# Optimization experiments

Measured on AMD Instinct MI355X. Metric: run time of the kernel, lower is better.

The kernel has to match this reference:

```python
"""Hybrid decoder trunk: macaron SwiGLU FFNs around a Hymba-style parallel-head-group token mixer.

Each layer (pre-RMSNorm, plain residual adds):
  x = x + 1/2 * SwiGLU_1(RMSNorm(x))
  x = x + W_out [ PoolMixer(A) | ForgettingAttention(B) | ConformerConv(C) ](RMSNorm(x) @ W_in)
  x = x + 1/2 * SwiGLU_2(RMSNorm(x))
followed by one final RMSNorm.

Inputs : x (BATCH, SEQ, D_MODEL) float32 plus per-layer parameters stacked on a leading DEPTH axis.
Output : (BATCH, SEQ, D_MODEL) float32.
All token mixers are causal (position t reads positions <= t).
"""
import math
import jax, jax.numpy as jnp
from jax import lax

D_MODEL = 1024
BATCH = 4
SEQ = 8192
DEPTH = 2

D_MIX = D_MODEL
D_FF = 2816
NORM_EPS = 1e-6

POOL_WINDOWS = (2, 4, 8, 16)
POOL_GROUPS = len(POOL_WINDOWS)
POOL_GROUP_DIM = 64
POOL_WIDTH = POOL_GROUPS * POOL_GROUP_DIM

ATTN_HEADS = 8
HEAD_DIM = 64
ATTN_WIDTH = ATTN_HEADS * HEAD_DIM
Q_BLOCK = 128

CONV_WIDTH_CH = D_MIX - POOL_WIDTH - ATTN_WIDTH
CONV_KERNEL = 31

IN_COLS = POOL_WIDTH + 3 * ATTN_WIDTH + ATTN_HEADS + 2 * CONV_WIDTH_CH


def rms_norm(x, g):
    x32 = x.astype(jnp.float32)
    y = x32 * lax.rsqrt(jnp.mean(x32 * x32, axis=-1, keepdims=True) + NORM_EPS)
    return (y * g.astype(jnp.float32)).astype(x.dtype)


def layer_norm(x, g, b):
    x32 = x.astype(jnp.float32)
    mu = jnp.mean(x32, axis=-1, keepdims=True)
    xc = x32 - mu
    var = jnp.mean(xc * xc, axis=-1, keepdims=True)
    y = xc * lax.rsqrt(var + NORM_EPS)
    return (y * g.astype(jnp.float32) + b.astype(jnp.float32)).astype(x.dtype)


def swiglu(h, w_gate, w_up, w_down):
    return (jax.nn.silu(h @ w_gate) * (h @ w_up)) @ w_down


def causal_window_mean(u, w):
    """Trailing mean over the last w positions (fewer at the start), cumulative-sum form. u: (B,S,C)."""
    S = u.shape[1]
    u32 = u.astype(jnp.float32)
    cs = jnp.cumsum(u32, axis=1)
    lagged = jnp.pad(cs, ((0, 0), (w, 0), (0, 0)))[:, :S]
    count = jnp.minimum(jnp.arange(S) + 1, w).astype(jnp.float32)
    return ((cs - lagged) / count[None, :, None]).astype(u.dtype)


def pool_mixer(u, pool_w, pool_scale):
    """u: (B,S,POOL_WIDTH) -> (B,S,POOL_WIDTH). Group g: mean over trailing window w_g minus token, per-group linear, per-channel scale."""
    B, S, _ = u.shape
    ug = u.reshape(B, S, POOL_GROUPS, POOL_GROUP_DIM)
    pooled = jnp.stack(
        [causal_window_mean(ug[:, :, g], w) - ug[:, :, g] for g, w in enumerate(POOL_WINDOWS)],
        axis=2)
    mixed = jnp.einsum('bsgc,gcd->bsgd', pooled, pool_w)
    return mixed.reshape(B, S, POOL_WIDTH) * pool_scale


def forgetting_attention(q, k, v, z_f, forget_bias):
    """q,k,v: (B,S,H,Dh); z_f: (B,S,H) forget-gate logits. logit[t,s] = q.k/sqrt(d) + F[t] - F[s], F = cumsum log f."""
    B, S, H, Dh = q.shape
    n_blk = S // Q_BLOCK
    scale = 1.0 / math.sqrt(Dh)
    log_f = jax.nn.log_sigmoid(z_f.astype(jnp.float32) + forget_bias.astype(jnp.float32))
    F = jnp.cumsum(log_f, axis=1).transpose(0, 2, 1)
    qh = q.transpose(0, 2, 1, 3)
    kh = k.transpose(0, 2, 1, 3)
    vh = v.transpose(0, 2, 1, 3)
    q_blocks = qh.reshape(B, H, n_blk, Q_BLOCK, Dh).transpose(2, 0, 1, 3, 4)
    F_blocks = F.reshape(B, H, n_blk, Q_BLOCK).transpose(2, 0, 1, 3)
    k_pos = jnp.arange(S)

    def one_block(args):
        q_i, F_i, i = args
        s = jnp.einsum('bhqd,bhkd->bhqk', q_i, kh).astype(jnp.float32) * scale
        s = s + F_i[..., None] - F[:, :, None, :]
        q_pos = i * Q_BLOCK + jnp.arange(Q_BLOCK)
        mask = k_pos[None, :] <= q_pos[:, None]
        s = jnp.where(mask[None, None], s, -jnp.inf)
        p = jax.nn.softmax(s, axis=-1)
        return jnp.einsum('bhqk,bhkd->bhqd', p.astype(vh.dtype), vh)

    out = lax.map(one_block, (q_blocks, F_blocks, jnp.arange(n_blk)))
    return out.transpose(1, 0, 3, 2, 4).reshape(B, S, H * Dh)


def conformer_conv(h_glu, conv_w, conv_b, ln_g, ln_b):
    """h_glu: (B,S,2C) pointwise-projected input. GLU -> causal depthwise conv (31) -> LayerNorm -> swish.
    The closing pointwise projection is the C-rows of the shared output projection."""
    a, g = jnp.split(h_glu, 2, axis=-1)
    u = a * jax.nn.sigmoid(g)
    y = lax.conv_general_dilated(
        u, conv_w[:, None, :].astype(u.dtype), window_strides=(1,),
        padding=[(CONV_KERNEL - 1, 0)], dimension_numbers=('NWC', 'WIO', 'NWC'),
        feature_group_count=CONV_WIDTH_CH) + conv_b
    return jax.nn.silu(layer_norm(y, ln_g, ln_b))


def token_mixer(h, w_in, pool_w, pool_scale, forget_bias, conv_w, conv_b, conv_ln_g, conv_ln_b, w_out):
    B, S, _ = h.shape
    p = h @ w_in
    o = 0
    u_pool = p[..., o:o + POOL_WIDTH]; o += POOL_WIDTH
    q = p[..., o:o + ATTN_WIDTH]; o += ATTN_WIDTH
    k = p[..., o:o + ATTN_WIDTH]; o += ATTN_WIDTH
    v = p[..., o:o + ATTN_WIDTH]; o += ATTN_WIDTH
    z_f = p[..., o:o + ATTN_HEADS]; o += ATTN_HEADS
    h_glu = p[..., o:o + 2 * CONV_WIDTH_CH]
    shp = (B, S, ATTN_HEADS, HEAD_DIM)
    y_a = pool_mixer(u_pool, pool_w, pool_scale)
    y_b = forgetting_attention(q.reshape(shp), k.reshape(shp), v.reshape(shp), z_f, forget_bias)
    y_c = conformer_conv(h_glu, conv_w, conv_b, conv_ln_g, conv_ln_b)
    return jnp.concatenate([y_a, y_b, y_c], axis=-1) @ w_out


def setup_inputs(seed: int = 0) -> dict:
    key = jax.random.key(seed)
    ks = jax.random.split(key, 24)

    def nrm(k, shape, scale):
        return jax.random.normal(k, shape, jnp.float32) * scale

    def gain(k, shape):
        return 1.0 + 0.02 * jax.random.normal(k, shape, jnp.float32)

    L = DEPTH
    return {
        "x": nrm(ks[0], (BATCH, SEQ, D_MODEL), 1.0),
        "ffn1_norm": gain(ks[1], (L, D_MODEL)),
        "ffn1_w_gate": nrm(ks[2], (L, D_MODEL, D_FF), D_MODEL ** -0.5),
        "ffn1_w_up": nrm(ks[3], (L, D_MODEL, D_FF), D_MODEL ** -0.5),
        "ffn1_w_down": nrm(ks[4], (L, D_FF, D_MODEL), D_FF ** -0.5),
        "mix_norm": gain(ks[5], (L, D_MODEL)),
        "w_in": nrm(ks[6], (L, D_MODEL, IN_COLS), D_MODEL ** -0.5),
        "pool_w": nrm(ks[7], (L, POOL_GROUPS, POOL_GROUP_DIM, POOL_GROUP_DIM), POOL_GROUP_DIM ** -0.5),
        "pool_scale": gain(ks[8], (L, POOL_WIDTH)),
        "forget_bias": 2.0 + 0.1 * jax.random.normal(ks[9], (L, ATTN_HEADS), jnp.float32),
        "conv_w": nrm(ks[10], (L, CONV_KERNEL, CONV_WIDTH_CH), CONV_KERNEL ** -0.5),
        "conv_b": nrm(ks[11], (L, CONV_WIDTH_CH), 0.02),
        "conv_ln_g": gain(ks[12], (L, CONV_WIDTH_CH)),
        "conv_ln_b": nrm(ks[13], (L, CONV_WIDTH_CH), 0.02),
        "w_out": nrm(ks[14], (L, D_MIX, D_MODEL), D_MIX ** -0.5),
        "ffn2_norm": gain(ks[15], (L, D_MODEL)),
        "ffn2_w_gate": nrm(ks[16], (L, D_MODEL, D_FF), D_MODEL ** -0.5),
        "ffn2_w_up": nrm(ks[17], (L, D_MODEL, D_FF), D_MODEL ** -0.5),
        "ffn2_w_down": nrm(ks[18], (L, D_FF, D_MODEL), D_FF ** -0.5),
        "final_norm": gain(ks[19], (D_MODEL,)),
    }


def reference(x, ffn1_norm, ffn1_w_gate, ffn1_w_up, ffn1_w_down, mix_norm, w_in, pool_w, pool_scale,
              forget_bias, conv_w, conv_b, conv_ln_g, conv_ln_b, w_out, ffn2_norm, ffn2_w_gate,
              ffn2_w_up, ffn2_w_down, final_norm):
    for l in range(DEPTH):
        x = x + 0.5 * swiglu(rms_norm(x, ffn1_norm[l]), ffn1_w_gate[l], ffn1_w_up[l], ffn1_w_down[l])
        x = x + token_mixer(rms_norm(x, mix_norm[l]), w_in[l], pool_w[l], pool_scale[l], forget_bias[l],
                            conv_w[l], conv_b[l], conv_ln_g[l], conv_ln_b[l], w_out[l])
        x = x + 0.5 * swiglu(rms_norm(x, ffn2_norm[l]), ffn2_w_gate[l], ffn2_w_up[l], ffn2_w_down[l])
    return rms_norm(x, final_norm)
```

## Files before the change

### kernel.hip

```cpp
#include <hip/hip_runtime.h>
#include <hip/hip_cooperative_groups.h>
#include <hip/hip_bf16.h>
#include <cstdio>
#include <cstdint>
#include <cmath>
namespace cg = cooperative_groups;
namespace pg8 {
#define PG8_LAS __attribute__((address_space(3)))
typedef unsigned short bf16_t;
typedef short bf16x8 __attribute__((ext_vector_type(8)));
typedef float f32x4 __attribute__((ext_vector_type(4)));
typedef unsigned u32x4 __attribute__((ext_vector_type(4)));
constexpr int BM = 256, BK = 64, HALF = 128, HTB = HALF * BK * 2  , STAGE_BYTES = 8 * HTB, NXCD = 8, WGM = 8;

__host__ __device__ __forceinline__ int lds_byte(int r, int c) { const int st = (r >> 4) * 2 + (c >> 5), rr = r & 15, cc = c & 31, ob = rr * 64 + cc * 2; return st * 1024 + (ob ^ (((ob >> 9) & 1) << 5)); }
__host__ __device__ __forceinline__ void stage_rc(int b, int& R, int& C) { const int st = b / 1024, sb = b % 1024, swz = sb ^ (((sb >> 9) & 1) << 5); R = (st >> 1) * 16 + swz / 64; C = (st & 1) * 32 + (swz % 64) / 2; }
__host__ __device__ __forceinline__ int perm32(int rho) { const int n = rho >> 4, i = rho & 15; return 8 * (i >> 2) + 4 * n + (i & 3); }

struct Unit { int pm, pn; };
struct Gemm { const bf16_t* A; const bf16_t* Bt; int M, N, K; };

struct StaticOrder {
    int nM, nN, nwg, G, c;
    __host__ __device__ void init(int M, int N, int G_, int c_) { nM = M / BM; nN = N / BM; nwg = nM * nN; G = G_; c = c_; }
    __host__ __device__ bool next(int i, Unit& u) const {
        const long L = (long)i * G + c; if (L >= nwg) return false;
        int wgid = (int)L; { const int q = nwg / NXCD, r = nwg % NXCD, xcd = wgid % NXCD, off = wgid / NXCD; wgid = (xcd < r ? xcd * (q + 1) : r * (q + 1) + (xcd - r) * q) + off; }
        const int nig = WGM * nN, gid = wgid / nig, fm = gid * WGM, gsz = (nM - fm) < WGM ? (nM - fm) : WGM;
        u.pm = fm + ((wgid % nig) % gsz); u.pn = (wgid % nig) / gsz; return true;
    }
    __device__ __forceinline__ void a_ready(const Unit&) const {}
    __device__ __forceinline__ void done(const Unit&) const {}
};

__device__ __forceinline__ unsigned cvt_pk_bf16(float lo, float hi) { unsigned r; asm volatile("v_cvt_pk_bf16_f32 %0, %1, %2" : "=v"(r) : "v"(lo), "v"(hi)); return r; }
typedef float f32x2 __attribute__((ext_vector_type(2)));
__device__ __forceinline__ float sigm(float x) { return __builtin_amdgcn_rcpf(1.0f + __builtin_amdgcn_exp2f(-1.4426950408889634f * x)); }
__device__ __forceinline__ float row_rinv(const float* SS, int row) {
    const f32x4* p = (const f32x4*)(SS + (size_t)row * 16);
    const f32x4 a = p[0], b = p[1], c = p[2], d = p[3];
    const float s = (((a[0] + a[1]) + (a[2] + a[3])) + ((b[0] + b[1]) + (b[2] + b[3]))) + (((c[0] + c[1]) + (c[2] + c[3])) + ((d[0] + d[1]) + (d[2] + d[3])));
    return 1.0f / sqrtf(s * (1.0f / 1024.0f) + 1e-6f);
}
__device__ __forceinline__ float rinv_of(const PG8_LAS float* rt, const float* SS, int pm, int row) { return rt ? rt[((pm >> 3) & 3) * 256 + (row & 255)] : row_rinv(SS, row); }
struct EpiGLU {
    static constexpr bool PERM = true, AFTER_DRAIN = false;
    bf16_t* H; int ldh; const float* SS; const PG8_LAS float* rt;
    __device__ __forceinline__ void operator()(const f32x4 (&acc)[2][2][4][2], const Unit& u, int wr, int wc, int fr, int fq) const {
        const int row0 = u.pm * BM + wr * 64 + fr, col0 = u.pn * HALF + wc * 32 + 8 * fq;
#pragma unroll
        for (int ai = 0; ai < 2; ++ai)
#pragma unroll
            for (int m = 0; m < 4; ++m) { const int row = row0 + ai * HALF + m * 16; const float ri = rinv_of(rt, SS, u.pm, row);
                u32x4 w; unsigned ww[4];
#pragma unroll
                for (int n = 0; n < 2; ++n) { const f32x4 g = acc[ai][0][m][n] * ri, up = acc[ai][1][m][n] * ri; const f32x4 t = g * (-1.4426950408889634f); f32x4 e, r;
#pragma unroll
                    for (int i = 0; i < 4; ++i) e[i] = __builtin_amdgcn_exp2f(t[i]);
                    e = e + 1.0f;
#pragma unroll
                    for (int i = 0; i < 4; ++i) r[i] = __builtin_amdgcn_rcpf(e[i]);
                    const f32x4 hv = (g * up) * r;
                    ww[2 * n] = cvt_pk_bf16(hv[0], hv[1]); ww[2 * n + 1] = cvt_pk_bf16(hv[2], hv[3]); }
                w.x = ww[0]; w.y = ww[1]; w.z = ww[2]; w.w = ww[3];
                __builtin_nontemporal_store(w, (u32x4*)(H + (size_t)row * ldh + col0));
                if (m & 1) asm volatile("" ::: "memory"); }
    }
};
struct EpiRes {
    static constexpr bool PERM = false, AFTER_DRAIN = false;
    const float* base; float* out; bf16_t* xb; float* SS; float scale;
    __device__ __forceinline__ void operator()(const f32x4 (&acc)[2][2][4][2], const Unit& u, int wr, int wc, int fr, int fq) const {
        typedef unsigned u32x2v __attribute__((ext_vector_type(2)));
        const int col0 = u.pn * BM + wc * 32 + 4 * fq;
#pragma unroll
        for (int ai = 0; ai < 2; ++ai)
#pragma unroll
            for (int m = 0; m < 4; ++m) { const int row = u.pm * BM + ai * HALF + wr * 64 + m * 16 + fr; const size_t off = (size_t)row * 1024 + col0; float s = 0.f;
#pragma unroll
                for (int bj = 0; bj < 2; ++bj)
#pragma unroll
                    for (int n = 0; n < 2; ++n) { const f32x4 bs = *(const f32x4*)(base + off + bj * HALF + n * 16); const f32x4 o = bs + acc[ai][bj][m][n] * scale;
                        *(f32x4*)(out + off + bj * HALF + n * 16) = o; s += (o[0] * o[0] + o[1] * o[1]) + (o[2] * o[2] + o[3] * o[3]);
                        u32x2v w; w.x = cvt_pk_bf16(o[0], o[1]); w.y = cvt_pk_bf16(o[2], o[3]); *(u32x2v*)(xb + off + bj * HALF + n * 16) = w; }
                s += __shfl_xor(s, 16); s += __shfl_xor(s, 32);
                if (fq == 0) SS[(size_t)row * 16 + 4 * u.pn + wc] = s;
                if (m & 1) asm volatile("" ::: "memory"); }
    }
};
struct EpiWin {
    static constexpr bool PERM = true, AFTER_DRAIN = false;
    bf16_t *UP, *Q, *K, *V, *CU; float* LF2; const float* SS; const float* fb; float qscale; int seq; unsigned* kmax; const PG8_LAS float* rt;
    __device__ __forceinline__ void operator()(const f32x4 (&acc)[2][2][4][2], const Unit& u, int wr, int wc, int fr, int fq) const {
        const int pn = u.pn; const int row0 = u.pm * BM + wr * 64 + fr;
        if (pn <= 6) {
            bf16_t* dst; int ld, colt; float sc = 1.f;
            if (pn == 0) { dst = UP; ld = 256; colt = 0; } else if (pn <= 2) { dst = Q; ld = 512; colt = (pn - 1) * 256; sc = qscale; } else if (pn <= 4) { dst = K; ld = 512; colt = (pn - 3) * 256; } else { dst = V; ld = 512; colt = (pn - 5) * 256; }
            const int col0 = colt + wc * 32 + 8 * fq; const bool isk = (pn == 3 || pn == 4); float hm[2] = {0.f, 0.f};
#pragma unroll
            for (int ai = 0; ai < 2; ++ai)
#pragma unroll
                for (int m = 0; m < 4; ++m) { const int row = row0 + ai * HALF + m * 16; const float ri = rinv_of(rt, SS, u.pm, row) * sc; bf16_t* rowp = dst + (size_t)row * ld + col0;
#pragma unroll
                    for (int bj = 0; bj < 2; ++bj) { const f32x4 v0 = acc[ai][bj][m][0] * ri, v1 = acc[ai][bj][m][1] * ri; u32x4 w;
                        w.x = cvt_pk_bf16(v0[0], v0[1]); w.y = cvt_pk_bf16(v0[2], v0[3]); w.z = cvt_pk_bf16(v1[0], v1[1]); w.w = cvt_pk_bf16(v1[2], v1[3]); *(u32x4*)(rowp + bj * HALF) = w;
                        if (isk) { float q = ((v0[0] * v0[0] + v0[1] * v0[1]) + (v0[2] * v0[2] + v0[3] * v0[3])) + ((v1[0] * v1[0] + v1[1] * v1[1]) + (v1[2] * v1[2] + v1[3] * v1[3]));
                            q += __shfl_xor(q, 16); q += __shfl_xor(q, 32); hm[bj] = __builtin_fmaxf(hm[bj], q); } }
                    if (m & 1) asm volatile("" ::: "memory"); }
            if (isk) {
#pragma unroll
                for (int bj = 0; bj < 2; ++bj) { float q = hm[bj];
#pragma unroll
                    for (int o = 1; o < 16; o <<= 1) q = __builtin_fmaxf(q, __shfl_xor(q, o));
                    if (fr == 0 && fq == 0) __hip_atomic_fetch_max(kmax + ((u.pm * BM) / seq) * 8 + (pn - 3) * 4 + 2 * bj + (wc >> 1), __float_as_uint(q), __ATOMIC_RELAXED, __HIP_MEMORY_SCOPE_AGENT); } }
        } else if (pn <= 8) {
            const int col0 = (pn - 7) * HALF + wc * 32 + 8 * fq;
#pragma unroll
            for (int ai = 0; ai < 2; ++ai)
#pragma unroll
                for (int m = 0; m < 4; ++m) { const int row = row0 + ai * HALF + m * 16; const float ri = rinv_of(rt, SS, u.pm, row); unsigned ww[4];
#pragma unroll
                    for (int n = 0; n < 2; ++n) { const f32x4 a = acc[ai][0][m][n] * ri, g = acc[ai][1][m][n] * ri; f32x4 hv;
#pragma unroll
                        for (int i = 0; i < 4; ++i) hv[i] = a[i] * sigm(g[i]);
                        ww[2 * n] = cvt_pk_bf16(hv[0], hv[1]); ww[2 * n + 1] = cvt_pk_bf16(hv[2], hv[3]); }
                    u32x4 w; w.x = ww[0]; w.y = ww[1]; w.z = ww[2]; w.w = ww[3];
                    *(u32x4*)(CU + (size_t)row * 256 + col0) = w;
                    if (m & 1) asm volatile("" ::: "memory"); }
        } else {
            if (wc == 0 && fq == 0) {
                const f32x4 b0 = *(const f32x4*)(fb), b1 = *(const f32x4*)(fb + 4);
#pragma unroll
                for (int ai = 0; ai < 2; ++ai)
#pragma unroll
                    for (int m = 0; m < 4; ++m) { const int row = row0 + ai * HALF + m * 16; const float ri = rinv_of(rt, SS, u.pm, row); const int b = row / seq, t = row - b * seq;
#pragma unroll
                        for (int n = 0; n < 2; ++n)
#pragma unroll
                            for (int i = 0; i < 4; ++i) { const float y = acc[ai][0][m][n][i] * ri + (n == 0 ? b0[i] : b1[i]);
                                const float e = __builtin_amdgcn_exp2f(-1.4426950408889634f * __builtin_fabsf(y));
                                const float lf2 = -(__builtin_fmaxf(-y, 0.f) * 1.4426950408889634f + __builtin_amdgcn_logf(1.0f + e));
                                LF2[((size_t)(b * 8 + 4 * n + i)) * seq + t] = lf2; } }
            }
        }
    }
};

template <class Epi, class Sched, bool ALIGN_EPI = false, bool SP2 = false>
__device__ __forceinline__ void gemm_phase(PG8_LAS unsigned char* lds, const Gemm g, const Sched& S, const Epi& E) {
    int tid_ = threadIdx.x; asm volatile("" : "+v"(tid_));
    const int tid = tid_, wid = __builtin_amdgcn_readfirstlane(tid >> 6), lane = tid & 63, wr = wid >> 2, wc = wid & 3, fr = lane & 15, fq = lane >> 4;
    const int K = g.K, nt = K / BK;
    unsigned voffA[2], voffB[2];
#pragma unroll
    for (int i = 0; i < 2; ++i) { int R, C; stage_rc(tid * 16 + i * 8192, R, C); const int Rb = Epi::PERM ? ((R & ~31) + perm32(R & 31)) : R;
        voffA[i] = (unsigned)(R * K + C) * 2u; voffB[i] = (unsigned)(Rb * K + C) * 2u; }
    const size_t kstep = (size_t)(BK * 2);
    const size_t hstep = (size_t)HALF * K * 2;
    const size_t tstep = 2 * hstep;
    const unsigned ldsw = (unsigned)wid * 1024u;
    const int aoff = lds_byte(wr * 64 + fr, fq * 8), boff = lds_byte(wc * 32 + fr, fq * 8);
#define PG8_SA(b, h) (((b) * 2 + (h)) * HTB)
#define PG8_SB(b, h) ((4 + (b) * 2 + (h)) * HTB)
#define PG8_STAGE(bufoff, gbase, voff) do { _Pragma("unroll") for (int _i = 0; _i < 2; ++_i) \
        __builtin_amdgcn_global_load_lds((const unsigned*)((const char*)(gbase) + (voff)[_i]), (PG8_LAS unsigned*)(lds + (bufoff) + ldsw + _i * 8192), 16, 0, 0); } while (0)
#define PG8_LDA(dst, b, h) do { _Pragma("unroll") for (int m = 0; m < 4; ++m) _Pragma("unroll") for (int k = 0; k < 2; ++k) dst[m][k] = *(const PG8_LAS bf16x8*)(lds + PG8_SA(b, h) + aoff + m * 2048 + k * 1024); } while (0)
#define PG8_LDB(dst, b, h) do { _Pragma("unroll") for (int n = 0; n < 2; ++n) _Pragma("unroll") for (int k = 0; k < 2; ++k) dst[n][k] = *(const PG8_LAS bf16x8*)(lds + PG8_SB(b, h) + boff + n * 2048 + k * 1024); } while (0)
#define PG8_MMA(ai, bj, At, Bt) do { __builtin_amdgcn_s_setprio(1); _Pragma("unroll") for (int m = 0; m < 4; ++m) _Pragma("unroll") for (int n = 0; n < 2; ++n) _Pragma("unroll") for (int k = 0; k < 2; ++k) \
        acc[ai][bj][m][n] = __builtin_amdgcn_mfma_f32_16x16x32_bf16(Bt[n][k], At[m][k], acc[ai][bj][m][n], 0, 0, 0); __builtin_amdgcn_s_setprio(0); } while (0)
#define PG8_WAIT_V(n) asm volatile("s_waitcnt vmcnt(" #n ")" ::: "memory")
#define PG8_WAIT_L(n) asm volatile("s_waitcnt lgkmcnt(" #n ")" ::: "memory")
#define PG8_BAR __builtin_amdgcn_s_barrier()
#define PG8_SCHED __builtin_amdgcn_sched_barrier(0)
    Unit cur, nxt; int ui = 0;
    if (!S.next(0, cur)) return;
    f32x4 acc[2][2][4][2];
#pragma unroll
    for (int a = 0; a < 2; ++a)
#pragma unroll
        for (int b = 0; b < 2; ++b)
#pragma unroll
            for (int m = 0; m < 4; ++m)
#pragma unroll
                for (int n = 0; n < 2; ++n) acc[a][b][m][n] = (f32x4){0.f, 0.f, 0.f, 0.f};
    bf16x8 At[4][2], B0[2][2], B1[2][2];
    const char* cA = (const char*)g.A + (size_t)cur.pm * tstep; const char* cB = (const char*)g.Bt + (size_t)cur.pn * tstep;
    S.a_ready(cur);
    if constexpr (SP2) {
        PG8_STAGE(PG8_SB(0, 0), cB, voffB); PG8_STAGE(PG8_SB(0, 1), cB + hstep, voffB); PG8_STAGE(PG8_SA(0, 0), cA, voffA); PG8_STAGE(PG8_SA(0, 1), cA + hstep, voffA);
        if (wr == 1) PG8_BAR;
        PG8_WAIT_V(2); PG8_BAR;
        PG8_STAGE(PG8_SB(1, 0), cB + kstep, voffB); PG8_STAGE(PG8_SA(1, 0), cA + kstep, voffA); PG8_STAGE(PG8_SB(1, 1), cB + hstep + kstep, voffB);
        PG8_WAIT_V(6); PG8_BAR;
    } else {
        PG8_STAGE(PG8_SB(0, 0), cB, voffB); PG8_STAGE(PG8_SA(0, 0), cA, voffA); PG8_STAGE(PG8_SB(0, 1), cB + hstep, voffB); PG8_STAGE(PG8_SA(0, 1), cA + hstep, voffA);
        if (wr == 1) PG8_BAR;
        PG8_WAIT_V(4); PG8_BAR;
        PG8_STAGE(PG8_SB(1, 0), cB + kstep, voffB); PG8_STAGE(PG8_SA(1, 0), cA + kstep, voffA); PG8_STAGE(PG8_SB(1, 1), cB + hstep + kstep, voffB);
        PG8_WAIT_V(6); PG8_BAR;
    }
    for (;;) {
        const bool has_next = S.next(ui + 1, nxt);
        const char* nA = has_next ? (const char*)g.A + (size_t)nxt.pm * tstep : cA; const char* nB = has_next ? (const char*)g.Bt + (size_t)nxt.pn * tstep : cB;
        for (int t = 0; t < nt; t += 2) {
            const bool last = (t == nt - 2);
            const char* a1 = cA + (size_t)(t + 1) * kstep;
            const char* a2 = last ? nA : cA + (size_t)(t + 2) * kstep; const char* b2 = last ? nB : cB + (size_t)(t + 2) * kstep;
            const char* a3 = a2 + kstep; const char* b3 = b2 + kstep;
            if (last && has_next) S.a_ready(nxt);
            if constexpr (SP2) {
            PG8_LDB(B0, 0, 0); PG8_LDB(B1, 0, 1); PG8_SCHED; PG8_LDA(At, 0, 0); PG8_STAGE(PG8_SA(1, 1), a1 + hstep, voffA);
            PG8_WAIT_V(8); PG8_WAIT_L(0); PG8_BAR; PG8_MMA(0, 0, At, B0); PG8_MMA(0, 1, At, B1); PG8_BAR; PG8_SCHED;
            PG8_LDA(At, 0, 1); PG8_STAGE(PG8_SB(0, 0), b2, voffB); PG8_STAGE(PG8_SB(0, 1), b2 + hstep, voffB); PG8_STAGE(PG8_SA(0, 0), a2, voffA);
            PG8_WAIT_V(8); PG8_WAIT_L(0); PG8_BAR; PG8_MMA(1, 0, At, B0); PG8_MMA(1, 1, At, B1); PG8_BAR; PG8_SCHED;
            PG8_LDB(B0, 1, 0); PG8_LDB(B1, 1, 1); PG8_SCHED; PG8_LDA(At, 1, 0); PG8_STAGE(PG8_SA(0, 1), a2 + hstep, voffA);
            PG8_WAIT_V(8); PG8_WAIT_L(0); PG8_BAR; PG8_MMA(0, 0, At, B0); PG8_MMA(0, 1, At, B1); PG8_BAR; PG8_SCHED;
            PG8_LDA(At, 1, 1); PG8_STAGE(PG8_SB(1, 0), b3, voffB); PG8_STAGE(PG8_SB(1, 1), b3 + hstep, voffB); PG8_STAGE(PG8_SA(1, 0), a3, voffA);
            PG8_WAIT_V(8); PG8_WAIT_L(0); PG8_BAR; PG8_MMA(1, 0, At, B0); PG8_MMA(1, 1, At, B1); PG8_BAR; PG8_SCHED;
            } else {
            PG8_LDB(B0, 0, 0); PG8_SCHED; PG8_LDA(At, 0, 0); PG8_STAGE(PG8_SA(1, 1), a1 + hstep, voffA);
            PG8_WAIT_L(8); PG8_BAR; PG8_WAIT_L(0); PG8_MMA(0, 0, At, B0); PG8_BAR; PG8_SCHED;
            PG8_LDB(B1, 0, 1); PG8_STAGE(PG8_SB(0, 0), b2, voffB);
            PG8_BAR; PG8_WAIT_L(0); PG8_MMA(0, 1, At, B1); PG8_BAR;
            PG8_LDA(At, 0, 1); PG8_STAGE(PG8_SA(0, 0), a2, voffA);
            PG8_BAR; PG8_WAIT_L(0); PG8_MMA(1, 0, At, B0); PG8_BAR; PG8_SCHED;
            PG8_STAGE(PG8_SB(0, 1), b2 + hstep, voffB);
            PG8_WAIT_V(6); PG8_BAR; PG8_MMA(1, 1, At, B1); PG8_BAR;
            PG8_LDB(B0, 1, 0); PG8_SCHED; PG8_LDA(At, 1, 0); PG8_STAGE(PG8_SA(0, 1), a2 + hstep, voffA);
            PG8_WAIT_L(8); PG8_BAR; PG8_WAIT_L(0); PG8_MMA(0, 0, At, B0); PG8_BAR; PG8_SCHED;
            PG8_LDB(B1, 1, 1); PG8_STAGE(PG8_SB(1, 0), b3, voffB);
            PG8_BAR; PG8_WAIT_L(0); PG8_MMA(0, 1, At, B1); PG8_BAR;
            PG8_LDA(At, 1, 1); PG8_STAGE(PG8_SA(1, 0), a3, voffA);
            PG8_BAR; PG8_WAIT_L(0); PG8_MMA(1, 0, At, B0); PG8_BAR; PG8_SCHED;
            PG8_STAGE(PG8_SB(1, 1), b3 + hstep, voffB);
            PG8_WAIT_V(6); PG8_BAR; PG8_MMA(1, 1, At, B1); PG8_BAR;
            }
        }
// ... 482 lines not shown
#pragma unroll
              for (int j = 0; j < 4; ++j) s += (v[q][j].x * v[q][j].x + v[q][j].y * v[q][j].y) + (v[q][j].z * v[q][j].z + v[q][j].w * v[q][j].w);
              s = wave_sum(s);
              GAS unsigned long long* o8 = (GAS unsigned long long*)(XB + (size_t)m * D) + lane;
#pragma unroll
              for (int j = 0; j < 4; ++j) o8[64 * j] = (unsigned long long)pk2(v[q][j].x, v[q][j].y) | ((unsigned long long)pk2(v[q][j].z, v[q][j].w) << 32);
              if (lane < 16) SS[(size_t)m * 16 + lane] = lane == 0 ? s : 0.f; } } }
}
__device__ __forceinline__ f32x4 unpk4(v2u v) { return (f32x4){bflo(v.x), bfhi(v.x), bflo(v.y), bfhi(v.y)}; }
__device__ __forceinline__ void mix_local(LAS unsigned char* lds, int vcu, int G, const bf16* UP, const bf16* CU, bf16* Y, const float* cw, const float* cb, const float* lg, const float* lb) {
    int t_ = threadIdx.x; asm volatile("" : "+v"(t_)); const int lane = t_ & 63, wave = __builtin_amdgcn_readfirstlane(t_ >> 6);
    LAS float* wl = (LAS float*)(lds + RING_OFF);
    for (int i = wave * 64 + lane; i < 31 * 256; i += NWAVES * 64) wl[i] = cw[i];
    __syncthreads();
    const int grp = lane >> 4, wwin = 2 << grp;
#pragma unroll 1
    for (int un = vcu * NWAVES + wave; un < M / 16; un += G * NWAVES) {
        const int row0 = un * 16, t0 = row0 & (SEQ - 1);
#ifndef NO_POOL
#pragma unroll 1
        for (int pg = 0; pg < 2; ++pg) {
            const int rb = row0 + 8 * pg, tb = t0 + 8 * pg;
            v2u r[23];
#pragma unroll
            for (int k = 0; k < 23; ++k) { const bool in = tb - 15 + k >= 0; const unsigned msk = in ? 0xffffffffu : 0u; const bf16* rp = UP + (size_t)(in ? rb - 15 + k : rb) * 256; r[k] = *(const GAS v2u*)(rp + 4 * lane); r[k].x &= msk; r[k].y &= msk; }
            f32x4 S = {0.f, 0.f, 0.f, 0.f};
#pragma unroll
            for (int k = 0; k < 16; ++k) { const f32x4 f = unpk4(r[15 - k]); if (k < wwin) S += f; }
#pragma unroll
            for (int i = 0; i < 8; ++i) {
                const f32x4 cur = unpk4(r[15 + i]);
                if (i > 0) { const v2u o = (grp == 0) ? r[15 + i - 2] : (grp == 1) ? r[15 + i - 4] : (grp == 2) ? r[15 + i - 8] : r[15 + i - 16]; S += cur - unpk4(o); }
                const int t = tb + i, cnt = (t + 1 < wwin) ? t + 1 : wwin;
                const f32x4 p = S * (1.0f / (float)cnt) - cur;
                v2u o2; o2.x = pk2(p[0], p[1]); o2.y = pk2(p[2], p[3]); *(GAS v2u*)(Y + (size_t)(rb + i) * D + 4 * lane) = o2;
            }
        }
#endif
#ifndef NO_CONV
        asm volatile("" ::: "memory");
#pragma unroll 1
        for (int gi = 0; gi < 2; ++gi) {
            const int rb = row0 + 8 * gi, tb = t0 + 8 * gi;
            f32x4 acc[8]; { const f32x4 cb4 = *(const f32x4*)(cb + 4 * lane);
#pragma unroll
            for (int i = 0; i < 8; ++i) acc[i] = cb4; }
#pragma unroll
            for (int hf = 0; hf < 2; ++hf) {
                constexpr int JN[2] = {16, 15}; const int jlo = 16 * hf;
                f32x4 wv[16];
#pragma unroll
                for (int j = 0; j < 16; ++j) if (j < JN[hf]) wv[j] = *(const LAS f32x4*)(wl + (jlo + j) * 256 + 4 * lane);
#pragma unroll
                for (int rr = 0; rr < 23; ++rr) { const int r = jlo + rr;
                    if (rr < JN[hf] + 7) {
                        const bool in = tb - 30 + r >= 0; const unsigned msk = in ? 0xffffffffu : 0u; const bf16* rp = CU + (size_t)(in ? rb - 30 + r : rb) * 256; v2u v = *(const GAS v2u*)(rp + 4 * lane); v.x &= msk; v.y &= msk;
                        const f32x4 f = unpk4(v);
#pragma unroll
                        for (int i = 0; i < 8; ++i) { const int j = rr - i; if (j >= 0 && j < JN[hf]) acc[i] += wv[j] * f; }
                        if ((rr & 7) == 7) asm volatile("" ::: "memory");
                    } }
                asm volatile("" ::: "memory");
            }
            const f32x4 g4 = *(const f32x4*)(lg + 4 * lane), b4 = *(const f32x4*)(lb + 4 * lane);
#pragma unroll
            for (int i = 0; i < 8; ++i) { const f32x4 a = acc[i];
                const float mean = wave_sum((a[0] + a[1]) + (a[2] + a[3])) * (1.0f / 256.0f); const f32x4 d = a - mean;
                const float var = wave_sum((d[0] * d[0] + d[1] * d[1]) + (d[2] * d[2] + d[3] * d[3])) * (1.0f / 256.0f); const float rs = 1.0f / sqrtf(var + 1e-6f);
                const f32x4 yn = d * rs * g4 + b4; f32x4 o4;
#pragma unroll
                for (int q = 0; q < 4; ++q) o4[q] = yn[q] * pg8::sigm(yn[q]);
                v2u o; o.x = pk2(o4[0], o4[1]); o.y = pk2(o4[2], o4[3]); *(GAS v2u*)(Y + (size_t)(rb + i) * D + 768 + 4 * lane) = o; }
        }
#endif
    }
    __syncthreads();
}
__device__ __forceinline__ void final_norm(float* X, const float* SS, const float* g, int vcu, int G, int wave, int lane) {
    { int t_ = threadIdx.x; asm volatile("" : "+v"(t_)); lane = t_ & 63; wave = __builtin_amdgcn_readfirstlane(t_ >> 6); }
    const int gw = vcu * NWAVES + wave, NGW = G * NWAVES;
    f32x4 gv[4];
#pragma unroll
    for (int j = 0; j < 4; ++j) gv[j] = *((const f32x4*)g + lane + 64 * j);
    for (int m = gw; m < M; m += NGW) { const float ri = pg8::row_rinv(SS, m); GAS f32x4* xr = (GAS f32x4*)(X + (size_t)m * D) + lane;
#pragma unroll
        for (int j = 0; j < 4; ++j) { const f32x4 v = xr[64 * j]; xr[64 * j] = v * ri * gv[j]; } }
}

constexpr int RT_OFF = LDSCTL_OFF + 1024;
static_assert(RT_OFF + 4096 <= LDS_BYTES, "LDS map");
__device__ __forceinline__ const LAS float* fill_rinv(LAS unsigned char* lds, const pg8::StaticOrder& S, const float* SS) {
    int tid_ = threadIdx.x; asm volatile("" : "+v"(tid_));
    LAS float* rt = (LAS float*)(lds + RT_OFF);
    pg8::Unit u; int sp0 = -1, sp1 = -1, sp2 = -1, sp3 = -1; bool ok = true;
    for (int i = 0; S.next(i, u); ++i) { const int sl = (u.pm >> 3) & 3; const int cur = sl == 0 ? sp0 : sl == 1 ? sp1 : sl == 2 ? sp2 : sp3;
        if (cur != u.pm) { if (cur != -1) ok = false;
            if (sl == 0) sp0 = u.pm; else if (sl == 1) sp1 = u.pm; else if (sl == 2) sp2 = u.pm; else sp3 = u.pm;
            if (tid_ < 256) rt[sl * 256 + tid_] = pg8::row_rinv(SS, u.pm * 256 + tid_); } }
    __syncthreads();
    return ok ? (const LAS float*)rt : (const LAS float*)nullptr;
}
constexpr int N_PHASES = 2 + 7 * DEPTH;

__global__ void __launch_bounds__(NWAVES * 64, 2) mk_fwd(Args args) {
    extern __shared__ __attribute__((aligned(16))) unsigned char lds_raw[];
    LAS unsigned char* lds = (LAS unsigned char*)lds_raw;
    volatile LAS unsigned* MISC = (volatile LAS unsigned*)(lds + MISC_OFF);
    const int tid = threadIdx.x, lane = tid & 63, wave = __builtin_amdgcn_readfirstlane(tid >> 6);
    const int G = gridDim.x; const int bx = blockIdx.x; const int vcu = (G % 8 == 0) ? (bx % 8) * (G / 8) + bx / 8 : bx;
    unsigned char* ws = args.ws;
    cg::grid_group grid = cg::this_grid();
    for (int u = tid; u < (LDS_BYTES - LDSCTL_OFF) / 4; u += NWAVES * 64) ((LAS unsigned*)(lds + LDSCTL_OFF))[u] = 0u;
    __syncthreads();
#if !MK_USE_CG
    XcdBarrier bar = xcd_barrier_post((unsigned*)(ws + WS_CTL) + CW_BAR, MISC + 8);
#define GRID_BAR() xcd_barrier(bar)
#else
#define GRID_BAR() grid.sync()
#endif
    const int lo = args.ph_lo, hi = args.ph_hi;
#define IN(k) (lo <= (k) && (k) < hi)
#define SEAM(k) do { if (IN(k) && IN((k) + 1)) GRID_BAR(); } while (0)
    float* X = args.out;
    bf16* XB = (bf16*)(ws + WS_XB); float* SS = (float*)(ws + WS_SS); float* LF2 = (float*)(ws + WS_LF);
    bf16* HB = (bf16*)(ws + WS_R); bf16* UP = (bf16*)(ws + WS_UP); bf16* QB_ = (bf16*)(ws + WS_Q); bf16* KB = (bf16*)(ws + WS_K); bf16* VB = (bf16*)(ws + WS_V);
    bf16* CUB = (bf16*)(ws + WS_CU); bf16* YB = (bf16*)(ws + WS_Y);

    if (IN(0)) {
#ifndef REP_P0
#define REP_P0 1
#endif
        for (int rep_ = 0; rep_ < REP_P0; ++rep_) { p0_prologue(args, ws, lds, vcu, G, wave, lane); __syncthreads(); }
        __syncthreads();
        if (IN(1)) grid.sync();
    }
#pragma unroll 1
    for (int l = 0; l < DEPTH; ++l) {
        const int p0 = 1 + 7 * l;
        unsigned char* wl = ws + WS_W + (size_t)l * W_LAYER;
#pragma unroll 1
        for (int f = 0; f < 2; ++f) {
            const int pa = p0 + 5 * f;
            if (IN(pa)) {
                pg8::Gemm g{XB, (const bf16*)(wl + (f ? W_GU2 : W_GU1)), M, NGU, D}; pg8::StaticOrder S; S.init(M, NGU, G, bx);
                pg8::EpiGLU E{HB, FF, SS, fill_rinv(lds, S, SS)};
#ifndef REP_GLU
#define REP_GLU 1
#endif
                for (int rep_ = 0; rep_ < REP_GLU; ++rep_) pg8::gemm_phase<pg8::EpiGLU, pg8::StaticOrder, true, true>(lds + RING_OFF, g, S, E);
            }
            SEAM(pa);
            if (IN(pa + 1)) {
                pg8::Gemm g{HB, (const bf16*)(wl + (f ? W_D2 : W_D1)), M, D, FF}; pg8::StaticOrder S; S.init(M, D, G, bx);
                pg8::EpiRes E{(l == 0 && f == 0) ? args.in[0] : X, X, XB, SS, 0.5f};
#ifndef DIS_RES
                pg8::gemm_phase<pg8::EpiRes, pg8::StaticOrder, true, true>(lds + RING_OFF, g, S, E);
#endif
            }
            SEAM(pa + 1);
            if (f == 0) {
                if (IN(p0 + 2)) {
                    pg8::Gemm g{XB, (const bf16*)(wl + W_WIN), M, NWIN, D}; pg8::StaticOrder S; S.init(M, NWIN, G, bx);
                    pg8::EpiWin E{UP, QB_, KB, VB, CUB, LF2, SS, args.in[9] + (size_t)l * NH, attn_body::C2, SEQ, (unsigned*)(ws + WS_CTL) + CW_KMAX + 32 * l, fill_rinv(lds, S, SS)};
#ifndef REP_WIN
#define REP_WIN 1
#endif
                    for (int rep_ = 0; rep_ < REP_WIN; ++rep_) pg8::gemm_phase<pg8::EpiWin, pg8::StaticOrder, true, true>(lds + RING_OFF, g, S, E);
                }
                SEAM(p0 + 2);
                if (IN(p0 + 3)) {
#ifndef REP_MIX
#define REP_MIX 1
#endif
                  for (int rep_ = 0; rep_ < REP_MIX; ++rep_) {
#ifndef DIS_MIX
                    mix_local(lds, vcu, G, UP, CUB, YB, args.in[10] + (size_t)l * 31 * 256, args.in[11] + (size_t)l * 256, args.in[12] + (size_t)l * 256, args.in[13] + (size_t)l * 256);
#endif
#ifndef DIS_ATTN
                    for (int v = vcu; v < 256; v += G) { const int bh = v >> 3, s = v & 7;
#pragma unroll 1
                        for (int i = 0; i < 4; ++i) { const int qb = (i == 0) ? s : (i == 1) ? 15 - s : (i == 2) ? 16 + s : 31 - s;
                            attn_body::attn_unit<8>(bh / NH, bh % NH, qb, (const attn_body::bf16*)QB_, (const attn_body::bf16*)KB, (const attn_body::bf16*)VB, (attn_body::bf16*)YB, LF2, (const unsigned*)(ws + WS_CTL) + CW_KMAX + 32 * l, (char*)lds_raw + RING_OFF); } }
#endif
                  }
                }
                SEAM(p0 + 3);
                if (IN(p0 + 4)) {
                    pg8::Gemm g{YB, (const bf16*)(wl + W_WOUT), M, D, D}; pg8::StaticOrder S; S.init(M, D, G, bx);
                    pg8::EpiRes E{X, X, XB, SS, 1.0f};
#ifndef DIS_RES2
                    pg8::gemm_phase<pg8::EpiRes, pg8::StaticOrder, true, true>(lds + RING_OFF, g, S, E);
#endif
                }
                SEAM(p0 + 4);
            }
        }
    }
    if (IN(N_PHASES - 1)) final_norm(X, SS, args.in[19], vcu, G, wave, lane);
#undef IN
#undef SEAM
}

extern "C" void kernel_launch(void* const* d_in, const int* in_sizes, int n_in, void* d_out, int out_size, void* d_ws, size_t ws_size, hipStream_t stream) {
    static int grid = 0;
    if (grid == 0) {
        if (n_in != 20 || in_sizes[0] != M * D || out_size != M * D || ws_size < WS_END) { fprintf(stderr, "kernel_launch: unexpected shapes (n_in %d, in0 %d, out %d, ws %zu); nothing launched\n", n_in, n_in > 0 ? in_sizes[0] : -1, out_size, ws_size); grid = -1; return; }
        int dev = 0, cus = 0, per_cu = 0;
        if (hipGetDevice(&dev) != hipSuccess || hipDeviceGetAttribute(&cus, hipDeviceAttributeMultiprocessorCount, dev) != hipSuccess) { grid = -1; return; }
        if (hipFuncSetAttribute((const void*)mk_fwd, hipFuncAttributeMaxDynamicSharedMemorySize, LDS_BYTES) != hipSuccess) { fprintf(stderr, "kernel_launch: hipFuncSetAttribute failed\n"); grid = -1; return; }
        if (hipOccupancyMaxActiveBlocksPerMultiprocessor(&per_cu, (const void*)mk_fwd, NWAVES * 64, LDS_BYTES) != hipSuccess || per_cu < 1) per_cu = 1;
        (void)hipGetLastError();
        grid = cus;
    }
    if (grid < 0) return;
    (void)hipMemsetAsync((char*)d_ws + WS_CTL, 0, CTL_ZERO_BYTES, stream);
    Args a{};
    for (int i = 0; i < 20; ++i) a.in[i] = (const float*)d_in[i];
    a.out = (float*)d_out; a.ws = (unsigned char*)d_ws;
#if MK_PER_PHASE
    for (int p = 0; p < N_PHASES; ++p) { a.ph_lo = p; a.ph_hi = p + 1; void* kargs[] = {&a};
        hipError_t e = hipLaunchCooperativeKernel((const void*)mk_fwd, dim3(grid), dim3(NWAVES * 64), kargs, LDS_BYTES, stream);
        if (e != hipSuccess) { fprintf(stderr, "kernel_launch: cooperative launch %d failed: %s\n", p, hipGetErrorString(e)); break; } }
#else
    a.ph_lo = 0; a.ph_hi = N_PHASES; void* kargs[] = {&a};
    hipError_t e = hipLaunchCooperativeKernel((const void*)mk_fwd, dim3(grid), dim3(NWAVES * 64), kargs, LDS_BYTES, stream);
    if (e != hipSuccess) fprintf(stderr, "kernel_launch: cooperative launch failed: %s (grid %d)\n", hipGetErrorString(e), grid);
#endif
}
```

Baseline: 3.122 ms.

## Keep residual stream in bf16 between layers, write fp32 only at end

The residual epilogue now reads its base from the bf16 copy (XB) rather than an fp32 buffer, and writes only bf16 except in the final FFN, which writes fp32 X. The sum of squares is computed from the rounded bf16 values so the norms stay consistent. This removes most fp32 residual reads and writes per residual GEMM, cutting memory traffic. It adds repeated bf16 rounding of the residual stream, which risks accuracy. The GLU hidden store also changes from a nontemporal store to a plain store.

Result: faster. 2.866 ms (-8.2%).

```diff
diff --git a/kernel.hip b/kernel.hip
--- a/kernel.hip
+++ b/kernel.hip
@@ -63,13 +63,13 @@
                     const f32x4 hv = (g * up) * r;
                     ww[2 * n] = cvt_pk_bf16(hv[0], hv[1]); ww[2 * n + 1] = cvt_pk_bf16(hv[2], hv[3]); }
                 w.x = ww[0]; w.y = ww[1]; w.z = ww[2]; w.w = ww[3];
-                __builtin_nontemporal_store(w, (u32x4*)(H + (size_t)row * ldh + col0));
+                *(u32x4*)(H + (size_t)row * ldh + col0) = w;
                 if (m & 1) asm volatile("" ::: "memory"); }
     }
 };
-struct EpiRes {
+template <bool BASE_F32, bool OUT_F32> struct EpiRes {
     static constexpr bool PERM = false, AFTER_DRAIN = false;
-    const float* base; float* out; bf16_t* xb; float* SS; float scale;
+    const float* basef; float* outf; bf16_t* xb; float* SS; float scale;
     __device__ __forceinline__ void operator()(const f32x4 (&acc)[2][2][4][2], const Unit& u, int wr, int wc, int fr, int fq) const {
         typedef unsigned u32x2v __attribute__((ext_vector_type(2)));
         const int col0 = u.pn * BM + wc * 32 + 4 * fq;
@@ -80,9 +80,14 @@
 #pragma unroll
                 for (int bj = 0; bj < 2; ++bj)
 #pragma unroll
-                    for (int n = 0; n < 2; ++n) { const f32x4 bs = *(const f32x4*)(base + off + bj * HALF + n * 16); const f32x4 o = bs + acc[ai][bj][m][n] * scale;
-                        *(f32x4*)(out + off + bj * HALF + n * 16) = o; s += (o[0] * o[0] + o[1] * o[1]) + (o[2] * o[2] + o[3] * o[3]);
-                        u32x2v w; w.x = cvt_pk_bf16(o[0], o[1]); w.y = cvt_pk_bf16(o[2], o[3]); *(u32x2v*)(xb + off + bj * HALF + n * 16) = w; }
+                    for (int n = 0; n < 2; ++n) { const size_t o_ = off + bj * HALF + n * 16; f32x4 bs;
+                        if constexpr (BASE_F32) bs = *(const f32x4*)(basef + o_);
+                        else { const u32x2v bw = *(const u32x2v*)(xb + o_); bs = (f32x4){__builtin_bit_cast(float, bw.x << 16), __builtin_bit_cast(float, bw.x & 0xffff0000u), __builtin_bit_cast(float, bw.y << 16), __builtin_bit_cast(float, bw.y & 0xffff0000u)}; }
+                        f32x4 o = bs + acc[ai][bj][m][n] * scale;
+                        if constexpr (OUT_F32) *(f32x4*)(outf + o_) = o;
+                        else { u32x2v w; w.x = cvt_pk_bf16(o[0], o[1]); w.y = cvt_pk_bf16(o[2], o[3]); *(u32x2v*)(xb + o_) = w;
+                            o = (f32x4){__builtin_bit_cast(float, w.x << 16), __builtin_bit_cast(float, w.x & 0xffff0000u), __builtin_bit_cast(float, w.y << 16), __builtin_bit_cast(float, w.y & 0xffff0000u)}; }
+                        s += (o[0] * o[0] + o[1] * o[1]) + (o[2] * o[2] + o[3] * o[3]); }
                 s += __shfl_xor(s, 16); s += __shfl_xor(s, 32);
                 if (fq == 0) SS[(size_t)row * 16 + 4 * u.pn + wc] = s;
                 if (m & 1) asm volatile("" ::: "memory"); }
@@ -871,10 +876,9 @@
             SEAM(pa);
             if (IN(pa + 1)) {
                 pg8::Gemm g{HB, (const bf16*)(wl + (f ? W_D2 : W_D1)), M, D, FF}; pg8::StaticOrder S; S.init(M, D, G, bx);
-                pg8::EpiRes E{(l == 0 && f == 0) ? args.in[0] : X, X, XB, SS, 0.5f};
-#ifndef DIS_RES
-                pg8::gemm_phase<pg8::EpiRes, pg8::StaticOrder, true, true>(lds + RING_OFF, g, S, E);
-#endif
+                if (l == 0 && f == 0) { pg8::EpiRes<true, false> E{args.in[0], nullptr, XB, SS, 0.5f}; pg8::gemm_phase<pg8::EpiRes<true, false>, pg8::StaticOrder, true, true>(lds + RING_OFF, g, S, E); }
+                else if (l == DEPTH - 1 && f == 1) { pg8::EpiRes<false, true> E{nullptr, X, XB, SS, 0.5f}; pg8::gemm_phase<pg8::EpiRes<false, true>, pg8::StaticOrder, true, true>(lds + RING_OFF, g, S, E); }
+                else { pg8::EpiRes<false, false> E{nullptr, nullptr, XB, SS, 0.5f}; pg8::gemm_phase<pg8::EpiRes<false, false>, pg8::StaticOrder, true, true>(lds + RING_OFF, g, S, E); }
             }
             SEAM(pa + 1);
             if (f == 0) {
@@ -906,10 +910,8 @@
                 SEAM(p0 + 3);
                 if (IN(p0 + 4)) {
                     pg8::Gemm g{YB, (const bf16*)(wl + W_WOUT), M, D, D}; pg8::StaticOrder S; S.init(M, D, G, bx);
-                    pg8::EpiRes E{X, X, XB, SS, 1.0f};
-#ifndef DIS_RES2
-                    pg8::gemm_phase<pg8::EpiRes, pg8::StaticOrder, true, true>(lds + RING_OFF, g, S, E);
-#endif
+                    pg8::EpiRes<false, false> E{nullptr, nullptr, XB, SS, 1.0f};
+                    pg8::gemm_phase<pg8::EpiRes<false, false>, pg8::StaticOrder, true, true>(lds + RING_OFF, g, S, E);
                 }
                 SEAM(p0 + 4);
             }
```
